# Kernel tuning notes

Hardware: AMD Instinct MI355X
Metric: run time of the kernel (lower is better)

The kernel has to match this reference:

```python
"""Hybrid bidirectional encoder trunk: interleaved chunked gMLP spatial-gating layers and FNet-style grouped Fourier mixing layers, each followed by a dense SwiGLU FFN.

Inputs:  x_prompt (BATCH, SEQ, D_MODEL), x_sample (DEC_BATCH, DEC_SEQ, D_MODEL), plus the shared weights.
Outputs: (y_prompt (BATCH, SEQ, D_MODEL), y_sample (DEC_BATCH, DEC_SEQ, D_MODEL)).
Layer i uses token mixer (i mod 2): 0 -> chunked gMLP spatial gating, 1 -> grouped 2-D Fourier mixing.
"""
import jax, jax.numpy as jnp
from jax import lax

D_MODEL = 4096
BATCH = 8
SEQ = 2048
DEPTH = 2
DEC_BATCH = 2
DEC_SEQ = 4096

N_MIXERS = 2
N_A_LAYERS = (DEPTH + 1) // 2
N_B_LAYERS = DEPTH // 2
CHUNK = 128
D_U = D_MODEL
A_HEADS = 32
A_HEAD_DIM = D_U // A_HEADS
B_GROUPS = 8
B_GROUP_DIM = D_MODEL // B_GROUPS
D_FF = -(-8 * D_MODEL // (3 * 256)) * 256
EPS = 1e-6


def rmsnorm(x, g):
    xf = x.astype(jnp.float32)
    r = lax.rsqrt(jnp.mean(xf * xf, axis=-1, keepdims=True) + EPS)
    return (xf * r * g.astype(jnp.float32)).astype(x.dtype)


def layernorm(x, g, b):
    xf = x.astype(jnp.float32)
    mu = jnp.mean(xf, axis=-1, keepdims=True)
    xc = xf - mu
    r = lax.rsqrt(jnp.mean(xc * xc, axis=-1, keepdims=True) + EPS)
    return (xc * r * g.astype(jnp.float32) + b.astype(jnp.float32)).astype(x.dtype)


def gmlp_mixer(h, w_in, ln_g, ln_b, w_s, b_s, w_out):
    B, S, _ = h.shape
    z = jax.nn.gelu(h @ w_in)
    u, v = jnp.split(z, 2, axis=-1)
    v = layernorm(v, ln_g, ln_b)
    v = v.reshape(B, S // CHUNK, CHUNK, A_HEADS, A_HEAD_DIM)
    s = jnp.einsum('hpq,bcqhd->bcphd', w_s, v) + jnp.transpose(b_s)[None, None, :, :, None]
    s = s.reshape(B, S, D_U)
    return (u * s) @ w_out


def fourier_mixer(h, w_out):
    B, S, D = h.shape
    hf = h.astype(jnp.float32).reshape(B, S, B_GROUPS, B_GROUP_DIM)
    y = jnp.fft.fft2(hf, axes=(1, 3), norm='ortho').real
    y = y.astype(h.dtype).reshape(B, S, D)
    return y @ w_out


def swiglu(h, w_gate, w_up, w_down):
    return (jax.nn.silu(h @ w_gate) * (h @ w_up)) @ w_down


def trunk(x, a_norm_g, a_w_in, a_ln_g, a_ln_b, a_w_s, a_b_s, a_w_out,
          b_norm_g, b_w_out, ffn_norm_g, ffn_w_gate, ffn_w_up, ffn_w_down, final_norm_g):
    for i in range(DEPTH):
        j = i // N_MIXERS
        if i % N_MIXERS == 0:
            x = x + gmlp_mixer(rmsnorm(x, a_norm_g[j]), a_w_in[j], a_ln_g[j], a_ln_b[j],
                               a_w_s[j], a_b_s[j], a_w_out[j])
        else:
            x = x + fourier_mixer(rmsnorm(x, b_norm_g[j]), b_w_out[j])
        x = x + swiglu(rmsnorm(x, ffn_norm_g[i]), ffn_w_gate[i], ffn_w_up[i], ffn_w_down[i])
    return rmsnorm(x, final_norm_g)


def setup_inputs(seed: int = 0) -> dict:
    key = jax.random.key(seed)
    ks = jax.random.split(key, 20)

    def nrm(k, shape, scale):
        return jax.random.normal(k, shape, jnp.float32) * scale

    return {
        "x_prompt": nrm(ks[0], (BATCH, SEQ, D_MODEL), 1.0),
        "x_sample": nrm(ks[1], (DEC_BATCH, DEC_SEQ, D_MODEL), 1.0),
        "a_norm_g": 1.0 + nrm(ks[2], (N_A_LAYERS, D_MODEL), 0.02),
        "a_w_in": nrm(ks[3], (N_A_LAYERS, D_MODEL, 2 * D_U), D_MODEL ** -0.5),
        "a_ln_g": 1.0 + nrm(ks[4], (N_A_LAYERS, D_U), 0.02),
        "a_ln_b": nrm(ks[5], (N_A_LAYERS, D_U), 0.02),
        "a_w_s": nrm(ks[6], (N_A_LAYERS, A_HEADS, CHUNK, CHUNK), CHUNK ** -0.5),
        "a_b_s": 1.0 + nrm(ks[7], (N_A_LAYERS, A_HEADS, CHUNK), 0.02),
        "a_w_out": nrm(ks[8], (N_A_LAYERS, D_U, D_MODEL), D_U ** -0.5),
        "b_norm_g": 1.0 + nrm(ks[9], (N_B_LAYERS, D_MODEL), 0.02),
        "b_w_out": nrm(ks[10], (N_B_LAYERS, D_MODEL, D_MODEL), D_MODEL ** -0.5),
        "ffn_norm_g": 1.0 + nrm(ks[11], (DEPTH, D_MODEL), 0.02),
        "ffn_w_gate": nrm(ks[12], (DEPTH, D_MODEL, D_FF), D_MODEL ** -0.5),
        "ffn_w_up": nrm(ks[13], (DEPTH, D_MODEL, D_FF), D_MODEL ** -0.5),
        "ffn_w_down": nrm(ks[14], (DEPTH, D_FF, D_MODEL), D_FF ** -0.5),
        "final_norm_g": 1.0 + nrm(ks[15], (D_MODEL,), 0.02),
    }


def reference(x_prompt, x_sample, a_norm_g, a_w_in, a_ln_g, a_ln_b, a_w_s, a_b_s, a_w_out,
              b_norm_g, b_w_out, ffn_norm_g, ffn_w_gate, ffn_w_up, ffn_w_down, final_norm_g):
    y_prompt = trunk(x_prompt, a_norm_g, a_w_in, a_ln_g, a_ln_b, a_w_s, a_b_s, a_w_out,
                     b_norm_g, b_w_out, ffn_norm_g, ffn_w_gate, ffn_w_up, ffn_w_down, final_norm_g)
    y_sample = trunk(x_sample, a_norm_g, a_w_in, a_ln_g, a_ln_b, a_w_s, a_b_s, a_w_out,
                     b_norm_g, b_w_out, ffn_norm_g, ffn_w_gate, ffn_w_up, ffn_w_down, final_norm_g)
    return (y_prompt, y_sample)
```

## Files before the change

### kernel.hip

```cpp
#include <hip/hip_runtime.h>
#include <cstdio>
#include <cstdint>

#ifndef MK_N_LAUNCHES
#define MK_N_LAUNCHES 1
#endif

namespace pg8 {
#define PG8_LAS __attribute__((address_space(3)))
typedef unsigned short bf16_t;
typedef short bf16x8 __attribute__((ext_vector_type(8)));
typedef float f32x4 __attribute__((ext_vector_type(4)));
typedef float f32x2 __attribute__((ext_vector_type(2)));
typedef unsigned u32x4 __attribute__((ext_vector_type(4)));
constexpr int BM = 256, BK = 64, HALF = 128, HTB = HALF * BK * 2  , STAGE_BYTES = 8 * HTB, NXCD = 8, WGM = 8;

__host__ __device__ __forceinline__ int lds_byte(int r, int c) { const int st = (r >> 4) * 2 + (c >> 5), rr = r & 15, cc = c & 31, ob = rr * 64 + cc * 2; return st * 1024 + (ob ^ (((ob >> 9) & 1) << 5)); }
__host__ __device__ __forceinline__ void stage_rc(int b, int& R, int& C) { const int st = b / 1024, sb = b % 1024, swz = sb ^ (((sb >> 9) & 1) << 5); R = (st >> 1) * 16 + swz / 64; C = (st & 1) * 32 + (swz % 64) / 2; }
__host__ __device__ __forceinline__ int perm32(int rho) { const int n = rho >> 4, i = rho & 15; return 8 * (i >> 2) + 4 * n + (i & 3); }

struct Unit { int pm, pn, aux; };
struct Gemm { const bf16_t* A; const bf16_t* Bt; int lda, ldb, K; size_t a_aux, b_aux; size_t a_tile, b_tile; int ksA, ksB; };

struct Order {
    int nM, nN, per, nwg, G, c;
    __device__ __forceinline__ void init(int nM_, int nN_, int nAux_, int G_, int c_) { nM = nM_; nN = nN_; per = nM_ * nN_; nwg = per * nAux_; G = G_; c = c_; }
    __device__ __forceinline__ bool next(int i, Unit& u) const {
        const long L = (long)i * G + c; if (L >= nwg) return false;
        int wgid = (int)L; { const int q = nwg / NXCD, r = nwg % NXCD, xcd = wgid % NXCD, off = wgid / NXCD; wgid = (xcd < r ? xcd * (q + 1) : r * (q + 1) + (xcd - r) * q) + off; }
        u.aux = wgid / per; const int w = wgid - u.aux * per;
        const int nig = WGM * nN, gid = w / nig, fm = gid * WGM, gsz = (nM - fm) < WGM ? (nM - fm) : WGM;
        u.pm = fm + ((w % nig) % gsz); u.pn = (w % nig) / gsz; return true;
    }
};

__device__ __forceinline__ unsigned cvt_pk_bf16(float lo, float hi) { unsigned r; asm volatile("v_cvt_pk_bf16_f32 %0, %1, %2" : "=v"(r) : "v"(lo), "v"(hi)); return r; }
__device__ __forceinline__ u32x4 pack8(const f32x4 v0, const f32x4 v1) { u32x4 w; w.x = cvt_pk_bf16(v0[0], v0[1]); w.y = cvt_pk_bf16(v0[2], v0[3]); w.z = cvt_pk_bf16(v1[0], v1[1]); w.w = cvt_pk_bf16(v1[2], v1[3]); return w; }
__device__ __forceinline__ f32x2 gelu_tanh_pk(f32x2 x) {
    const f32x2 x2 = x * x, u = x * (x2 * 0.0356774081f + 0.7978845608f), t = u * (-2.885390082f);
    f32x2 e; e.x = __builtin_amdgcn_exp2f(t.x); e.y = __builtin_amdgcn_exp2f(t.y);
    const f32x2 d = e + 1.0f; f32x2 r; r.x = __builtin_amdgcn_rcpf(d.x); r.y = __builtin_amdgcn_rcpf(d.y);
    return x * r;
}
__device__ __forceinline__ f32x4 gelu4(const f32x4 v) { const f32x2 a = gelu_tanh_pk((f32x2){v[0], v[1]}), b = gelu_tanh_pk((f32x2){v[2], v[3]}); return (f32x4){a.x, a.y, b.x, b.y}; }
__device__ __forceinline__ f32x2 swiglu_pk(f32x2 g, f32x2 u) {
    const f32x2 t = g * (-1.4426950409f); f32x2 e; e.x = __builtin_amdgcn_exp2f(t.x); e.y = __builtin_amdgcn_exp2f(t.y);
    const f32x2 d = e + 1.0f; f32x2 r; r.x = __builtin_amdgcn_rcpf(d.x); r.y = __builtin_amdgcn_rcpf(d.y);
    return g * r * u;
}
__device__ __forceinline__ f32x4 swiglu4(const f32x4 g, const f32x4 u) { const f32x2 a = swiglu_pk((f32x2){g[0], g[1]}, (f32x2){u[0], u[1]}), b = swiglu_pk((f32x2){g[2], g[3]}, (f32x2){u[2], u[3]}); return (f32x4){a.x, a.y, b.x, b.y}; }

struct EpiGelu {
    static constexpr bool PERM = true;
    bf16_t* O; int ldc;
    __device__ __forceinline__ void operator()(const f32x4 (&acc)[2][2][4][2], const Unit& u, int wr, int wc, int fr, int fq) const {
        const int row0 = u.pm * BM + wr * 64 + fr, col0 = u.pn * BM + wc * 32 + 8 * fq;
#pragma unroll
        for (int ai = 0; ai < 2; ++ai)
#pragma unroll
            for (int m = 0; m < 4; ++m) { bf16_t* rowp = O + (size_t)(row0 + ai * HALF + m * 16) * ldc + col0;
#pragma unroll
                for (int bj = 0; bj < 2; ++bj) *(u32x4*)(rowp + bj * HALF) = pack8(gelu4(acc[ai][bj][m][0]), gelu4(acc[ai][bj][m][1])); }
    }
};
struct EpiSwiglu {
    static constexpr bool PERM = true;
    bf16_t* O; int ldc;
    __device__ __forceinline__ void operator()(const f32x4 (&acc)[2][2][4][2], const Unit& u, int wr, int wc, int fr, int fq) const {
        const int row0 = u.pm * BM + wr * 64 + fr, col0 = u.pn * HALF + wc * 32 + 8 * fq;
#pragma unroll
        for (int ai = 0; ai < 2; ++ai)
#pragma unroll
            for (int m = 0; m < 4; ++m) { bf16_t* rowp = O + (size_t)(row0 + ai * HALF + m * 16) * ldc + col0;
                *(u32x4*)rowp = pack8(swiglu4(acc[ai][0][m][0], acc[ai][1][m][0]), swiglu4(acc[ai][0][m][1], acc[ai][1][m][1])); }
    }
};
struct EpiScale {
    static constexpr bool PERM = true;
    bf16_t* O; int ldc; float scale; int aux_rows;
    __device__ __forceinline__ void operator()(const f32x4 (&acc)[2][2][4][2], const Unit& u, int wr, int wc, int fr, int fq) const {
        const int row0 = u.aux * aux_rows + u.pm * BM + wr * 64 + fr, col0 = u.pn * BM + wc * 32 + 8 * fq;
#pragma unroll
        for (int ai = 0; ai < 2; ++ai)
#pragma unroll
            for (int m = 0; m < 4; ++m) { bf16_t* rowp = O + (size_t)(row0 + ai * HALF + m * 16) * ldc + col0;
#pragma unroll
                for (int bj = 0; bj < 2; ++bj) *(u32x4*)(rowp + bj * HALF) = pack8(acc[ai][bj][m][0] * scale, acc[ai][bj][m][1] * scale); }
    }
};
struct EpiRes {
    static constexpr bool PERM = false;
    const float* base0; const float* base1; int split_pm; float* out; int ldc;
    __device__ __forceinline__ void operator()(const f32x4 (&acc)[2][2][4][2], const Unit& u, int wr, int wc, int fr, int fq) const {
        const float* bp = (u.pm < split_pm) ? base0 + (size_t)u.pm * BM * ldc : base1 + (size_t)(u.pm - split_pm) * BM * ldc;
        float* op = out + (size_t)u.pm * BM * ldc;
        const int col0 = u.pn * BM + wc * 32 + 4 * fq;
#pragma unroll
        for (int ai = 0; ai < 2; ++ai)
#pragma unroll
            for (int m = 0; m < 4; ++m) { const size_t off = (size_t)(ai * HALF + wr * 64 + m * 16 + fr) * ldc + col0;
#pragma unroll
                for (int bj = 0; bj < 2; ++bj)
#pragma unroll
                    for (int n = 0; n < 2; ++n) { const f32x4 bs = *(const f32x4*)(bp + off + bj * HALF + n * 16); *(f32x4*)(op + off + bj * HALF + n * 16) = bs + acc[ai][bj][m][n]; }
                asm volatile("" ::: "memory"); }
    }
};
struct FoldGeom { int ntp, tpp, tps, kpp, kps, nbp; };
struct OrderFour {
    int ntile, nwg, G, c; FoldGeom fg;
    __device__ __forceinline__ void init(int ntile_, int ngrp, int G_, int c_, FoldGeom fg_) { ntile = ntile_; nwg = ntile_ * 2 * ngrp; G = G_; c = c_; fg = fg_; }
    __device__ __forceinline__ bool next(int i, Unit& u) const {
        const long L = (long)i * G + c; if (L >= nwg) return false;
        int wgid = (int)L; { const int q = nwg / NXCD, r = nwg % NXCD, xcd = wgid % NXCD, off = wgid / NXCD; wgid = (xcd < r ? xcd * (q + 1) : r * (q + 1) + (xcd - r) * q) + off; }
        const int per = ntile * 2; u.aux = wgid / per; const int w = wgid - u.aux * per, ft = w >> 1;
        const bool ho = (ft < fg.ntp) ? ((ft % fg.tpp) >= (fg.tpp + 1) / 2) : (((ft - fg.ntp) % fg.tps) >= (fg.tps + 1) / 2);
        u.pm = (w & 1) + (ho ? 2 : 0); u.pn = ft; return true;
    }
};
struct EpiFourA {
    static constexpr bool PERM = true;
    bf16_t* T; FoldGeom fg;
    __device__ __forceinline__ void operator()(const f32x4 (&acc)[2][2][4][2], const Unit& u, int wr, int wc, int fr, int fq) const {
        const int ft = u.pn; int KP, tt; size_t tb;
        if (ft < fg.ntp) { const int b = ft / fg.tpp; tt = ft - b * fg.tpp; KP = fg.kpp; tb = (size_t)b * 4096 * fg.kpp; }
        else { const int b = (ft - fg.ntp) / fg.tps; tt = (ft - fg.ntp) - b * fg.tps; KP = fg.kps; tb = (size_t)fg.nbp * 4096 * fg.kpp + (size_t)b * 4096 * fg.kps; }
        const int j0 = tt * BM + wc * 32 + 8 * fq, r0 = u.pm * BM + wr * 64 + fr;
        bf16_t* base = T + tb + j0;
#pragma unroll
        for (int ai = 0; ai < 2; ++ai)
#pragma unroll
            for (int m = 0; m < 4; ++m) { const int k2 = (r0 + ai * HALF + m * 16) & 511;
                bf16_t* p = base + (size_t)(u.aux * 512 + k2) * (size_t)KP;
#pragma unroll
                for (int bj = 0; bj < 2; ++bj) *(u32x4*)(p + bj * HALF) = pack8(acc[ai][bj][m][0], acc[ai][bj][m][1]); }
    }
};

template <class Epi, class Sched = Order, bool ALIGN_EPI = true>
__device__ __forceinline__ void gemm_phase(PG8_LAS unsigned char* lds, const Gemm g, const Sched& S, const Epi& E) {
    const int tid = threadIdx.x, wid = __builtin_amdgcn_readfirstlane(tid >> 6), lane = tid & 63, wr = wid >> 2, wc = wid & 3, fr = lane & 15, fq = lane >> 4;
    const int K = g.K, nt = K / BK;
    unsigned voffA[2], voffB[2];
#pragma unroll
    for (int i = 0; i < 2; ++i) { int R, C; stage_rc(tid * 16 + i * 8192, R, C); const int Rb = Epi::PERM ? ((R & ~31) + perm32(R & 31)) : R;
        voffA[i] = (unsigned)(R * g.lda + C) * 2u; voffB[i] = (unsigned)(Rb * g.ldb + C) * 2u; }
    const size_t ksA = (size_t)g.ksA, ksB = (size_t)g.ksB;
    const size_t hsA = (size_t)HALF * g.lda * 2, hsB = (size_t)HALF * g.ldb * 2;
    const unsigned ldsw = (unsigned)wid * 1024u;
    const int aoff = lds_byte(wr * 64 + fr, fq * 8), boff = lds_byte(wc * 32 + fr, fq * 8);
#define PG8_SA(b, h) (((b) * 2 + (h)) * HTB)
#define PG8_SB(b, h) ((4 + (b) * 2 + (h)) * HTB)
#define PG8_STAGE(bufoff, gbase, voff) do { _Pragma("unroll") for (int _i = 0; _i < 2; ++_i) \
        __builtin_amdgcn_global_load_lds((const unsigned*)((const char*)(gbase) + (voff)[_i]), (PG8_LAS unsigned*)(lds + (bufoff) + ldsw + _i * 8192), 16, 0, 0); } while (0)
#define PG8_LDA(dst, b, h) do { _Pragma("unroll") for (int m = 0; m < 4; ++m) _Pragma("unroll") for (int k = 0; k < 2; ++k) dst[m][k] = *(const PG8_LAS bf16x8*)(lds + PG8_SA(b, h) + aoff + m * 2048 + k * 1024); } while (0)
#define PG8_LDB(dst, b, h) do { _Pragma("unroll") for (int n = 0; n < 2; ++n) _Pragma("unroll") for (int k = 0; k < 2; ++k) dst[n][k] = *(const PG8_LAS bf16x8*)(lds + PG8_SB(b, h) + boff + n * 2048 + k * 1024); } while (0)
#define PG8_MMA(ai, bj, At, Bt) do { __builtin_amdgcn_s_setprio(1); _Pragma("unroll") for (int m = 0; m < 4; ++m) _Pragma("unroll") for (int n = 0; n < 2; ++n) _Pragma("unroll") for (int k = 0; k < 2; ++k) \
        acc[ai][bj][m][n] = __builtin_amdgcn_mfma_f32_16x16x32_bf16(Bt[n][k], At[m][k], acc[ai][bj][m][n], 0, 0, 0); __builtin_amdgcn_s_setprio(0); } while (0)
#define PG8_WAIT_V(n) asm volatile("s_waitcnt vmcnt(" #n ")" ::: "memory")
#define PG8_WAIT_L(n) asm volatile("s_waitcnt lgkmcnt(" #n ")" ::: "memory")
#define PG8_BAR __builtin_amdgcn_s_barrier()
#define PG8_SCHED __builtin_amdgcn_sched_barrier(0)
#define PG8_APTR(u) ((const char*)g.A + ((size_t)(u).pm * g.a_tile + (size_t)(u).aux * g.a_aux) * 2)
#define PG8_BPTR(u) ((const char*)g.Bt + ((size_t)(u).pn * g.b_tile + (size_t)(u).aux * g.b_aux) * 2)
    Unit cur, nxt; int ui = 0;
    if (!S.next(0, cur)) return;
    f32x4 acc[2][2][4][2];
#pragma unroll
    for (int a = 0; a < 2; ++a)
#pragma unroll
        for (int b = 0; b < 2; ++b)
#pragma unroll
            for (int m = 0; m < 4; ++m)
#pragma unroll
                for (int n = 0; n < 2; ++n) acc[a][b][m][n] = (f32x4){0.f, 0.f, 0.f, 0.f};
    bf16x8 At[4][2], B0[2][2], B1[2][2];
    const char* cA = PG8_APTR(cur); const char* cB = PG8_BPTR(cur);
    PG8_STAGE(PG8_SB(0, 0), cB, voffB); PG8_STAGE(PG8_SB(0, 1), cB + hsB, voffB); PG8_STAGE(PG8_SA(0, 0), cA, voffA); PG8_STAGE(PG8_SA(0, 1), cA + hsA, voffA);
    if (wr == 1) PG8_BAR;
    PG8_WAIT_V(2); PG8_BAR;
    PG8_STAGE(PG8_SB(1, 0), cB + ksB, voffB); PG8_STAGE(PG8_SA(1, 0), cA + ksA, voffA); PG8_STAGE(PG8_SB(1, 1), cB + hsB + ksB, voffB);
    PG8_WAIT_V(6); PG8_BAR;
    for (;;) {
        const bool has_next = S.next(ui + 1, nxt);
        const char* nA = has_next ? PG8_APTR(nxt) : cA; const char* nB = has_next ? PG8_BPTR(nxt) : cB;
        for (int t = 0; t < nt; t += 2) {
            const bool last = (t == nt - 2);
            const char* a1 = cA + (size_t)(t + 1) * ksA;
// ... 153 lines not shown
            XB_SPIN(xb_ld(&bar[XB_XGEN(b.x)]) == gen, bar);
            __builtin_amdgcn_fence(__ATOMIC_ACQUIRE, "agent");
            asm volatile("s_waitcnt vmcnt(0)" ::: "memory");
        }
    }
    __syncthreads();
}

struct Args { const float* in[16]; float* out; unsigned char* ws; int ph_lo, ph_hi; };
struct Frame {
    LAS unsigned char* lds;
    int tid, lane, wave, vcu, G;
};
__device__ __forceinline__ float wave_sum(float v) {
#pragma unroll
    for (int o = 1; o < 64; o <<= 1) v += __shfl_xor(v, o);
    return v;
}

__device__ __forceinline__ void p0_transpose_item(const float* W, int K, int N, bf16* WT, int mode, LAS bf16* scr, int item, int lane) {
    const int nblk = N / 64, kb = item / nblk, nb = item - kb * nblk, k0 = 64 * kb, n0 = 64 * nb;
    const int nq = lane & 15, kp = lane >> 4;
    const float* src = W + (size_t)(k0 + 2 * kp) * N + n0 + 4 * nq;
    f32x4 a[8], b[8];
#pragma unroll
    for (int j = 0; j < 8; ++j) { a[j] = *(const f32x4*)(src + (size_t)(8 * j) * N); b[j] = *(const f32x4*)(src + (size_t)(8 * j + 1) * N); }
#pragma unroll
    for (int j = 0; j < 8; ++j) {
#pragma unroll
        for (int i = 0; i < 4; ++i) *(LAS unsigned*)(scr + (4 * nq + i) * 72 + 8 * j + 2 * kp) = pk2(a[j][i], b[j][i]); }
    asm volatile("s_waitcnt lgkmcnt(0)" ::: "memory");
    const int c = lane & 7, nr = lane >> 3;
    const int drow0 = (mode == 0) ? n0 : ((n0 >> 7) * 256 + (n0 & 127) + (mode == 2 ? 128 : 0));
#pragma unroll
    for (int j = 0; j < 8; ++j) { const int n = nr + 8 * j; const v4u o = *(const LAS v4u*)(scr + n * 72 + 8 * c); const int dr = drow0 + n;
        *(v4u*)(WT + ((size_t)(dr >> 8) * (K >> 6) + (k0 >> 6)) * 16384 + (size_t)(dr & 255) * 64 + 8 * c) = o; }
    asm volatile("s_waitcnt lgkmcnt(0)" ::: "memory");
}

template <bool OUT_F32>
__device__ __forceinline__ void rmsnorm_rows(const Frame& F, const float* src0, const float* src1, int split_row, const float* g, bf16* outb, float* outf) {
    const int gw = F.vcu * NWAVES + F.wave, NGW = F.G * NWAVES;
    for (int m = gw; m < MT; m += NGW) {
        const float* xrow = (m < split_row) ? src0 + (size_t)m * DM : src1 + (size_t)(m - split_row) * DM;
        const f32x4* xr = (const f32x4*)xrow + F.lane;
        f32x4 v[16]; float s = 0.f;
#pragma unroll
        for (int j = 0; j < 16; ++j) { v[j] = xr[64 * j]; s += (v[j].x * v[j].x + v[j].y * v[j].y) + (v[j].z * v[j].z + v[j].w * v[j].w); }
        const float r = 1.0f / sqrtf(wave_sum(s) * (1.0f / DM) + EPS);
        const f32x4* gr = (const f32x4*)g + F.lane;
        if (OUT_F32) { f32x4* o = (f32x4*)(outf + (size_t)m * DM) + F.lane;
#pragma unroll
            for (int j = 0; j < 16; ++j) { const f32x4 gg = gr[64 * j]; o[64 * j] = v[j] * r * gg; } }
        else { v2u* o = (v2u*)(outb + (size_t)m * DM) + F.lane;
#pragma unroll
            for (int j = 0; j < 16; ++j) { const f32x4 gg = gr[64 * j]; const f32x4 y = v[j] * r * gg; v2u w; w.x = pk2(y.x, y.y); w.y = pk2(y.z, y.w); o[64 * j] = w; } }
    }
}

__device__ __forceinline__ void p0_prologue(const Frame& F, const Args& a) {
    unsigned char* ws = a.ws;
    LAS bf16* scr = (LAS bf16*)(F.lds + RING_OFF + F.wave * 16384);
    const int gw = F.vcu * NWAVES + F.wave, NGW = F.G * NWAVES;
    constexpr int I_IN = (DM / 64) * (2 * DM / 64), I_O = (DM / 64) * (DM / 64), I_GU = (DM / 64) * (DFF / 64), I_D = (DFF / 64) * (DM / 64);
    constexpr int NITEMS = I_IN + 2 * I_O + 4 * I_GU + 2 * I_D;
    for (int it = gw; it < NITEMS; it += NGW) {
        int r = it;
        if (r < I_IN) { p0_transpose_item(a.in[3], DM, 2 * DM, (bf16*)(ws + WS_WIN), 0, scr, r, F.lane); continue; } r -= I_IN;
        if (r < I_O) { p0_transpose_item(a.in[8], DM, DM, (bf16*)(ws + WS_WOA), 0, scr, r, F.lane); continue; } r -= I_O;
        if (r < I_O) { p0_transpose_item(a.in[10], DM, DM, (bf16*)(ws + WS_WOB), 0, scr, r, F.lane); continue; } r -= I_O;
        if (r < 4 * I_GU) { const int q = r / I_GU, l = q >> 1, up = q & 1; r -= q * I_GU;
            p0_transpose_item(a.in[up ? 13 : 12] + (size_t)l * DM * DFF, DM, DFF, (bf16*)(ws + WS_WGU + (size_t)l * WGU_BYTES), 1 + up, scr, r, F.lane); continue; } r -= 4 * I_GU;
        { const int l = r / I_D; r -= l * I_D; p0_transpose_item(a.in[14] + (size_t)l * DFF * DM, DFF, DM, (bf16*)(ws + WS_WD + (size_t)l * WD_BYTES), 0, scr, r, F.lane); }
    }
    const int gt = (F.vcu * NWAVES + F.wave) * 64 + F.lane, NGT = F.G * NWAVES * 64;
    for (int i = gt; i < NHEAD * CHUNK * CHUNK / 8; i += NGT) { const f32x4 x0 = ((const f32x4*)a.in[6])[2 * i], x1 = ((const f32x4*)a.in[6])[2 * i + 1];
        v4u o; o.x = pk2(x0.x, x0.y); o.y = pk2(x0.z, x0.w); o.z = pk2(x1.x, x1.y); o.w = pk2(x1.z, x1.w); ((v4u*)(ws + WS_WSB))[i] = o; }
    for (int i = gt; i < 1024 * 512 / 8; i += NGT) { const int r = i >> 6, c0 = (i & 63) * 8, k2 = r & 511, cs = r >> 9; float v[8];
#pragma unroll
        for (int j = 0; j < 8; ++j) { const int idx = (k2 * (c0 + j)) & 511; float sn, cn; sincospif((float)idx * (2.0f / 512.0f), &sn, &cn); v[j] = cs ? sn : cn; }
        v4u o; o.x = pk2(v[0], v[1]); o.y = pk2(v[2], v[3]); o.z = pk2(v[4], v[5]); o.w = pk2(v[6], v[7]); ((v4u*)(ws + WS_D512))[i] = o; }
#pragma unroll
    for (int which = 0; which < 2; ++which) {
        const int S = which ? S_S : S_P, KP = S + 256, kp8 = KP / 8; bf16* AD = (bf16*)(ws + (which ? WS_ADS : WS_ADP)); const float inv = 2.0f / (float)S;
        for (int i = gt; i < S * kp8; i += NGT) { const int k1 = i / kp8, k0 = (i - k1 * kp8) * 8; float v[8];
#pragma unroll
            for (int j = 0; j < 8; ++j) { const int k = k0 + j; int sidx; bool is_cos, zero = false;
                if (k <= S / 2) { sidx = k; is_cos = true; } else if (k < S / 2 + 256) { sidx = 0; is_cos = true; zero = true; } else { sidx = k - (S / 2 + 256) + 1; is_cos = false; zero = sidx > S / 2 - 1; }
                const int idx = (k1 * sidx) & (S - 1); float sn, cn; sincospif((float)idx * inv, &sn, &cn); v[j] = zero ? 0.0f : (is_cos ? cn : -sn); }
            v4u o; o.x = pk2(v[0], v[1]); o.y = pk2(v[2], v[3]); o.z = pk2(v[4], v[5]); o.w = pk2(v[6], v[7]);
            *(v4u*)(AD + (size_t)k1 * KP + k0) = o; }
    }
    rmsnorm_rows<false>(F, a.in[0], a.in[1], M_P, a.in[2], (bf16*)(ws + WS_XN), nullptr);
}

__device__ __forceinline__ void vstats_phase(const Frame& F, const Args& a) {
    const bf16* Z = (const bf16*)(a.ws + WS_BIG); float* STATS = (float*)(a.ws + WS_CTL) + CW_STATS;
    const int gw = F.vcu * NWAVES + F.wave, NGW = F.G * NWAVES, lane = F.lane;
    for (int m0 = gw; m0 < MT; m0 += 2 * NGW) {
        v4u raw[2][8]; float mean[2], rstd[2];
#pragma unroll
        for (int q = 0; q < 2; ++q) { const int m = m0 + q * NGW; const v4u* vr = (const v4u*)(Z + (size_t)(m < MT ? m : m0) * (2 * DM) + DM) + lane;
#pragma unroll
            for (int j = 0; j < 8; ++j) raw[q][j] = vr[64 * j]; }
#pragma unroll
        for (int q = 0; q < 2; ++q) { float s = 0.f;
#pragma unroll
            for (int j = 0; j < 8; ++j) s += (bf_lo(raw[q][j].x) + bf_hi(raw[q][j].x)) + (bf_lo(raw[q][j].y) + bf_hi(raw[q][j].y)) + (bf_lo(raw[q][j].z) + bf_hi(raw[q][j].z)) + (bf_lo(raw[q][j].w) + bf_hi(raw[q][j].w));
            mean[q] = wave_sum(s) * (1.0f / DM); }
#pragma unroll
        for (int q = 0; q < 2; ++q) { float s2 = 0.f;
#pragma unroll
            for (int j = 0; j < 8; ++j) {
#pragma unroll
                for (int e = 0; e < 4; ++e) { const float d0 = bf_lo(raw[q][j][e]) - mean[q], d1 = bf_hi(raw[q][j][e]) - mean[q]; s2 += d0 * d0 + d1 * d1; } }
            rstd[q] = 1.0f / sqrtf(wave_sum(s2) * (1.0f / DM) + EPS); }
#pragma unroll
        for (int q = 0; q < 2; ++q) { const int m = m0 + q * NGW; if (m < MT && lane == 0) { STATS[2 * m] = mean[q]; STATS[2 * m + 1] = rstd[q]; } }
    }
}
__device__ __forceinline__ void gate_phase(const Frame& F, const Args& a) {
    const bf16* Z = (const bf16*)(a.ws + WS_BIG); bf16* Gout = (bf16*)(a.ws + WS_XN); const bf16* WSB = (const bf16*)(a.ws + WS_WSB);
    const float* STATS = (const float*)(a.ws + WS_CTL) + CW_STATS;
    const float* ln_g = a.in[4]; const float* ln_b = a.in[5]; const float* b_s = a.in[7];
    constexpr int VP = 136, VT_BYTES = 128 * VP * 2;
    const int t = F.tid, lane = F.lane, w = F.wave, fr = lane & 15, fq = lane >> 4;
    const int q = t >> 2, cs = (t & 3) * 32, p = 16 * w + fr;
    for (int unit = F.vcu; unit < (MT / CHUNK) * 4; unit += F.G) {
        const int chunk = unit >> 2, hg = unit & 3, r0 = chunk * CHUNK;
        const float mean = STATS[2 * (r0 + q)], rstd = STATS[2 * (r0 + q) + 1];
        v4u raw[4];
        { const v4u* src = (const v4u*)(Z + (size_t)(r0 + q) * (2 * DM) + DM + (hg * 8) * HD + cs);
#pragma unroll
          for (int i = 0; i < 4; ++i) raw[i] = src[i]; }
#pragma unroll
        for (int hh = 0; hh < 8; ++hh) { const int h = hg * 8 + hh;
            LAS bf16* Vt = (LAS bf16*)(F.lds + RING_OFF + (hh & 1) * VT_BYTES);
            { const f32x4* gp = (const f32x4*)(ln_g + h * HD + cs); const f32x4* bp = (const f32x4*)(ln_b + h * HD + cs);
#pragma unroll
              for (int i = 0; i < 4; ++i) { const v4u rw = raw[i]; const f32x4 g0 = gp[2 * i], g1 = gp[2 * i + 1], b0 = bp[2 * i], b1 = bp[2 * i + 1];
                  float y[8];
                  y[0] = (bf_lo(rw.x) - mean) * rstd * g0.x + b0.x; y[1] = (bf_hi(rw.x) - mean) * rstd * g0.y + b0.y; y[2] = (bf_lo(rw.y) - mean) * rstd * g0.z + b0.z; y[3] = (bf_hi(rw.y) - mean) * rstd * g0.w + b0.w;
                  y[4] = (bf_lo(rw.z) - mean) * rstd * g1.x + b1.x; y[5] = (bf_hi(rw.z) - mean) * rstd * g1.y + b1.y; y[6] = (bf_lo(rw.w) - mean) * rstd * g1.z + b1.z; y[7] = (bf_hi(rw.w) - mean) * rstd * g1.w + b1.w;
#pragma unroll
                  for (int e = 0; e < 8; e += 2) { const unsigned pk = pk2(y[e], y[e + 1]); Vt[(cs + 8 * i + e) * VP + q] = (bf16)(pk & 0xffffu); Vt[(cs + 8 * i + e + 1) * VP + q] = (bf16)(pk >> 16); } } }
            if (hh < 7) { const v4u* src = (const v4u*)(Z + (size_t)(r0 + q) * (2 * DM) + DM + (h + 1) * HD + cs);
#pragma unroll
                for (int i = 0; i < 4; ++i) raw[i] = src[i]; }
            bf16x8 af[4];
#pragma unroll
            for (int ks = 0; ks < 4; ++ks) af[ks] = *(const bf16x8*)(WSB + ((size_t)h * CHUNK + p) * CHUNK + 32 * ks + 8 * fq);
            v2u uu[8];
#pragma unroll
            for (int ct = 0; ct < 8; ++ct) uu[ct] = *(const v2u*)(Z + (size_t)(r0 + p) * (2 * DM) + h * HD + 16 * ct + 4 * fq);
            const float bias = b_s[h * CHUNK + p];
            __syncthreads();
#pragma unroll
            for (int ct = 0; ct < 8; ++ct) { f32x4 acc = (f32x4){0.f, 0.f, 0.f, 0.f};
#pragma unroll
                for (int ks = 0; ks < 4; ++ks) { const bf16x8 bfr = *(const LAS bf16x8*)(Vt + (16 * ct + fr) * VP + 32 * ks + 8 * fq); acc = __builtin_amdgcn_mfma_f32_16x16x32_bf16(bfr, af[ks], acc, 0, 0, 0); }
                v2u o; o.x = pk2(bf_lo(uu[ct].x) * (acc[0] + bias), bf_hi(uu[ct].x) * (acc[1] + bias)); o.y = pk2(bf_lo(uu[ct].y) * (acc[2] + bias), bf_hi(uu[ct].y) * (acc[3] + bias));
                *(v2u*)(Gout + (size_t)(r0 + p) * DM + h * HD + 16 * ct + 4 * fq) = o; }
        }
        __syncthreads();
    }
}

__device__ __forceinline__ void fold_norm_phase(const Frame& F, const float* x, const float* g, bf16* FOLD) {
    const int gw = F.vcu * NWAVES + F.wave, NGW = F.G * NWAVES;
    constexpr int IT_P = S_P / 2 + 1, IT_S = S_S / 2 + 1, NIT = NB_P * IT_P + NB_S * IT_S;
    const f32x4* gr = (const f32x4*)g + F.lane;
    for (int it = gw; it < NIT; it += NGW) {
        int b, s, S, KP; size_t tok0, frow0;
        if (it < NB_P * IT_P) { b = it / IT_P; s = it - b * IT_P; S = S_P; KP = KP_P; tok0 = (size_t)b * S_P; frow0 = (size_t)b * KP_P; }
        else { const int r = it - NB_P * IT_P; b = r / IT_S; s = r - b * IT_S; S = S_S; KP = KP_S; tok0 = (size_t)M_P + (size_t)b * S_S; frow0 = (size_t)NB_P * KP_P + (size_t)b * KP_S; }
        const bool single = (s == 0) || (s == S / 2);
        const f32x4* xa = (const f32x4*)(x + (tok0 + s) * DM) + F.lane; const f32x4* xb = (const f32x4*)(x + (tok0 + (single ? s : S - s)) * DM) + F.lane;
        f32x4 va[16], vb[16]; float sa = 0.f, sb = 0.f;
#pragma unroll
        for (int j = 0; j < 16; ++j) { va[j] = xa[64 * j]; vb[j] = xb[64 * j]; sa += (va[j].x * va[j].x + va[j].y * va[j].y) + (va[j].z * va[j].z + va[j].w * va[j].w); sb += (vb[j].x * vb[j].x + vb[j].y * vb[j].y) + (vb[j].z * vb[j].z + vb[j].w * vb[j].w); }
        const float ra = 1.0f / sqrtf(wave_sum(sa) * (1.0f / DM) + EPS), rb = single ? 0.0f : 1.0f / sqrtf(wave_sum(sb) * (1.0f / DM) + EPS);
        v2u* oe = (v2u*)(FOLD + (frow0 + s) * DM) + F.lane; v2u* oo = (v2u*)(FOLD + (frow0 + S / 2 + 256 + (s - 1)) * DM) + F.lane;
#pragma unroll
        for (int j = 0; j < 16; ++j) { const f32x4 gg = gr[64 * j]; const f32x4 ya = va[j] * ra * gg, yb = vb[j] * rb * gg; const f32x4 he = ya + yb, ho = ya - yb;
            v2u w; w.x = pk2(he.x, he.y); w.y = pk2(he.z, he.w); oe[64 * j] = w;
            if (!single) { v2u q; q.x = pk2(ho.x, ho.y); q.y = pk2(ho.z, ho.w); oo[64 * j] = q; } }
    }
    for (int it = gw; it < (NB_P + NB_S) * 256; it += NGW) { const int bb = it >> 8, k = it & 255; int S; size_t frow0;
        if (bb < NB_P) { S = S_P; frow0 = (size_t)bb * KP_P; } else { S = S_S; frow0 = (size_t)NB_P * KP_P + (size_t)(bb - NB_P) * KP_S; }
        const size_t row = frow0 + (k < 255 ? (size_t)(S / 2 + 1 + k) : (size_t)(S + 255));
        v2u* o = (v2u*)(FOLD + row * DM) + F.lane; v2u z; z.x = 0u; z.y = 0u;
#pragma unroll
        for (int j = 0; j < 16; ++j) o[64 * j] = z; }
}

__global__ void __launch_bounds__(NWAVES * 64, 2) mega_fwd(Args args) {
    extern __shared__ __attribute__((aligned(16))) unsigned char lds_raw[];
    Frame F;
    F.lds = (LAS unsigned char*)lds_raw;
    F.tid = threadIdx.x; F.lane = F.tid & 63; F.wave = __builtin_amdgcn_readfirstlane(F.tid >> 6);
    F.G = gridDim.x; { const int bx = blockIdx.x; F.vcu = (F.G % 8 == 0) ? (bx % 8) * (F.G / 8) + bx / 8 : bx; }
    unsigned char* ws = args.ws;
    gu32* ctl = (gu32*)(ws + WS_CTL);
    volatile LAS unsigned* MISC = (volatile LAS unsigned*)(F.lds + MISC_OFF);
    for (int u = F.tid; u < (LDS_BYTES - LDSCTL_OFF) / 4; u += NWAVES * 64) ((LAS unsigned*)(F.lds + LDSCTL_OFF))[u] = 0u;
    __syncthreads();
    XcdBarrier bar; bar.bar = (unsigned*)(ctl + CW_BAR); bar.x = 0; bar.st = nullptr;
    if (N_LAUNCHES == 1) bar = xcd_barrier_post((unsigned*)(ctl + CW_BAR), MISC + 8);
    const int lo = args.ph_lo, hi = args.ph_hi;
#define IN(k) (lo <= (k) && (k) < hi)
#define SEAM(k) do { if (IN(k) && IN((k) + 1)) xcd_barrier(bar); } while (0)
    LAS unsigned char* ring = F.lds + RING_OFF;
    const int bx = (int)blockIdx.x;
    bf16* XN = (bf16*)(ws + WS_XN); bf16* BIG = (bf16*)(ws + WS_BIG);
    const float* xp = args.in[0]; const float* xs = args.in[1];

    if (IN(0)) { p0_prologue(F, args); } SEAM(0);
    if (IN(1)) { pg8::Gemm g{XN, (const bf16*)(ws + WS_WIN), DM, 64, DM, 0, 0, (size_t)256 * DM, (size_t)256 * DM, 128, 32768}; pg8::Order S; S.init(MT / 256, 2 * DM / 256, 1, F.G, bx);
        pg8::EpiGelu E{BIG, 2 * DM}; pg8::gemm_phase<pg8::EpiGelu>(ring, g, S, E); } SEAM(1);
    if (IN(2)) { vstats_phase(F, args); xcd_barrier(bar); gate_phase(F, args); } SEAM(2);
    if (IN(3)) { pg8::Gemm g{XN, (const bf16*)(ws + WS_WOA), DM, 64, DM, 0, 0, (size_t)256 * DM, (size_t)256 * DM, 128, 32768}; pg8::Order S; S.init(MT / 256, DM / 256, 1, F.G, bx);
        pg8::EpiRes E{xp, xs, M_P / 256, args.out, DM}; pg8::gemm_phase<pg8::EpiRes>(ring, g, S, E); } SEAM(3);
    if (IN(4)) { rmsnorm_rows<false>(F, args.out, args.out, MT, args.in[11], XN, nullptr); } SEAM(4);
    if (IN(5)) { pg8::Gemm g{XN, (const bf16*)(ws + WS_WGU), DM, 64, DM, 0, 0, (size_t)256 * DM, (size_t)256 * DM, 128, 32768}; pg8::Order S; S.init(MT / 256, 2 * DFF / 256, 1, F.G, bx);
        pg8::EpiSwiglu E{BIG, DFF}; pg8::gemm_phase<pg8::EpiSwiglu>(ring, g, S, E); } SEAM(5);
    if (IN(6)) { pg8::Gemm g{BIG, (const bf16*)(ws + WS_WD), DFF, 64, DFF, 0, 0, (size_t)256 * DFF, (size_t)256 * DFF, 128, 32768}; pg8::Order S; S.init(MT / 256, DM / 256, 1, F.G, bx);
        pg8::EpiRes E{args.out, args.out, 1 << 30, args.out, DM}; pg8::gemm_phase<pg8::EpiRes>(ring, g, S, E); } SEAM(6);
    bf16* FOLD = BIG; bf16* TB = (bf16*)(ws + WS_BIG + BIG_T_OFF);
    const pg8::FoldGeom fgeo{NB_P * FT_P, FT_P, FT_S, KP_P, KP_S, NB_P};
    if (IN(7)) { fold_norm_phase(F, args.out, args.in[9], FOLD); } SEAM(7);
    if (IN(8)) { pg8::Gemm g{(const bf16*)(ws + WS_D512), FOLD, GD, DM, GD, 0, (size_t)GD, (size_t)256 * GD, (size_t)256 * DM, 128, 128}; pg8::OrderFour S; S.init(NFT, NGRP, F.G, bx, fgeo);
        pg8::EpiFourA E{TB, fgeo}; pg8::gemm_phase<pg8::EpiFourA, pg8::OrderFour>(ring, g, S, E); } SEAM(8);
    if (IN(9)) {
        { pg8::Gemm g{(const bf16*)(ws + WS_ADP), TB, KP_P, KP_P, KP_P, 0, (size_t)DM * KP_P, (size_t)256 * KP_P, (size_t)256 * KP_P, 128, 128}; pg8::Order S; S.init(S_P / 256, DM / 256, NB_P, F.G, bx);
          pg8::EpiScale E{XN, DM, 0.0009765625f  , S_P}; pg8::gemm_phase<pg8::EpiScale>(ring, g, S, E); }
        { pg8::Gemm g{(const bf16*)(ws + WS_ADS), TB + (size_t)NB_P * DM * KP_P, KP_S, KP_S, KP_S, 0, (size_t)DM * KP_S, (size_t)256 * KP_S, (size_t)256 * KP_S, 128, 128}; pg8::Order S; S.init(S_S / 256, DM / 256, NB_S, F.G, bx);
          pg8::EpiScale E{XN + (size_t)M_P * DM, DM, 0.00069053396600248784f  , S_S}; pg8::gemm_phase<pg8::EpiScale>(ring, g, S, E); }
    } SEAM(9);
    if (IN(10)) { pg8::Gemm g{XN, (const bf16*)(ws + WS_WOB), DM, 64, DM, 0, 0, (size_t)256 * DM, (size_t)256 * DM, 128, 32768}; pg8::Order S; S.init(MT / 256, DM / 256, 1, F.G, bx);
        pg8::EpiRes E{args.out, args.out, 1 << 30, args.out, DM}; pg8::gemm_phase<pg8::EpiRes>(ring, g, S, E); } SEAM(10);
    if (IN(11)) { rmsnorm_rows<false>(F, args.out, args.out, MT, args.in[11] + DM, XN, nullptr); } SEAM(11);
    if (IN(12)) { pg8::Gemm g{XN, (const bf16*)(ws + WS_WGU + WGU_BYTES), DM, 64, DM, 0, 0, (size_t)256 * DM, (size_t)256 * DM, 128, 32768}; pg8::Order S; S.init(MT / 256, 2 * DFF / 256, 1, F.G, bx);
        pg8::EpiSwiglu E{BIG, DFF}; pg8::gemm_phase<pg8::EpiSwiglu>(ring, g, S, E); } SEAM(12);
    if (IN(13)) { pg8::Gemm g{BIG, (const bf16*)(ws + WS_WD + WD_BYTES), DFF, 64, DFF, 0, 0, (size_t)256 * DFF, (size_t)256 * DFF, 128, 32768}; pg8::Order S; S.init(MT / 256, DM / 256, 1, F.G, bx);
        pg8::EpiRes E{args.out, args.out, 1 << 30, args.out, DM}; pg8::gemm_phase<pg8::EpiRes>(ring, g, S, E); } SEAM(13);
    if (IN(14)) {
        rmsnorm_rows<true>(F, args.out, args.out, MT, args.in[15], nullptr, args.out);
        if (N_LAUNCHES == 1 && __hip_atomic_load((unsigned*)(ctl + CW_BAR) + XB_TMO, RLX_AGENT) != 0u) {
            const int gw = F.vcu * NWAVES + F.wave, NGW = F.G * NWAVES; const float q = __builtin_nanf("");
            for (int m = gw; m < MT; m += NGW) { f32x4* o = (f32x4*)(args.out + (size_t)m * DM) + F.lane;
#pragma unroll
                for (int j = 0; j < 16; ++j) o[64 * j] = (f32x4){q, q, q, q}; } }
    }
#undef IN
#undef SEAM
}

extern "C" void kernel_launch(void* const* d_in, const int* in_sizes, int n_in, void* d_out, int out_size, void* d_ws, size_t ws_size, hipStream_t stream) {
    static int grid = 0;
    if (grid == 0) {
        if (n_in != 16 || in_sizes[0] != M_P * DM || in_sizes[1] != M_S * DM || out_size != MT * DM || ws_size < WS_END) {
            fprintf(stderr, "kernel_launch: unexpected shapes (n_in %d, out %d, ws %zu, need %zu); nothing launched\n", n_in, out_size, ws_size, (size_t)WS_END); grid = -1; return; }
        int dev = 0, cus = 0, per_cu = 0;
        if (hipGetDevice(&dev) != hipSuccess || hipDeviceGetAttribute(&cus, hipDeviceAttributeMultiprocessorCount, dev) != hipSuccess) { grid = -1; return; }
        if (hipFuncSetAttribute((const void*)mega_fwd, hipFuncAttributeMaxDynamicSharedMemorySize, LDS_BYTES) != hipSuccess) { fprintf(stderr, "kernel_launch: hipFuncSetAttribute failed\n"); grid = -1; return; }
        if (hipOccupancyMaxActiveBlocksPerMultiprocessor(&per_cu, (const void*)mega_fwd, NWAVES * 64, LDS_BYTES) != hipSuccess || per_cu < 1)
            fprintf(stderr, "kernel_launch: note: occupancy query reports %d workgroups per CU\n", per_cu);
        (void)hipGetLastError();
        grid = cus;
    }
    if (grid < 0) return;
    if (hipMemsetAsync((char*)d_ws + WS_CTL, 0, CTL_ZERO_BYTES, stream) != hipSuccess) return;
    Args a{};
    for (int i = 0; i < 16; ++i) a.in[i] = (const float*)d_in[i];
    a.out = (float*)d_out; a.ws = (unsigned char*)d_ws;
    for (int li = 0; li < N_LAUNCHES; ++li) {
        a.ph_lo = (N_LAUNCHES == 1) ? 0 : li; a.ph_hi = (N_LAUNCHES == 1) ? N_PHASES : li + 1;
        hipLaunchKernelGGL(mega_fwd, dim3(grid), dim3(NWAVES * 64), LDS_BYTES, stream, a);
        const hipError_t le = hipPeekAtLastError();
        if (le != hipSuccess) { fprintf(stderr, "kernel_launch: launch %d failed: %s\n", li, hipGetErrorName(le)); break; }
    }
}
```

Measured before the change: 14.81 ms.

## Store bf16 GEMM activation operands in 256x64 tiled layout

Adds a tiled-offset helper that writes activations (normed XN, gated output, SwiGLU intermediate, fold buffer, Fourier intermediates and DFT matrices) as contiguous 256x64 tiles instead of row-major. The GEMM A-operand strides change so each K-step tile load reads one contiguous 32 KB block, the same way the pre-tiled weights are already read. The aim is fewer scattered row accesses and better cache-line and TLB locality on A loads. The cost is strided, scattered stores in every epilogue and normalization writer, and every producer and consumer must agree on the layout.

After: 14.69 ms. Within noise of the previous version (-0.8%).

```diff
diff --git a/kernel.hip b/kernel.hip
--- a/kernel.hip
+++ b/kernel.hip
@@ -18,6 +18,8 @@
 __host__ __device__ __forceinline__ int lds_byte(int r, int c) { const int st = (r >> 4) * 2 + (c >> 5), rr = r & 15, cc = c & 31, ob = rr * 64 + cc * 2; return st * 1024 + (ob ^ (((ob >> 9) & 1) << 5)); }
 __host__ __device__ __forceinline__ void stage_rc(int b, int& R, int& C) { const int st = b / 1024, sb = b % 1024, swz = sb ^ (((sb >> 9) & 1) << 5); R = (st >> 1) * 16 + swz / 64; C = (st & 1) * 32 + (swz % 64) / 2; }
 __host__ __device__ __forceinline__ int perm32(int rho) { const int n = rho >> 4, i = rho & 15; return 8 * (i >> 2) + 4 * n + (i & 3); }
+
+__host__ __device__ __forceinline__ size_t toff(int r, int c, int kt) { return ((size_t)(r >> 8) * kt + (c >> 6)) * 16384 + (size_t)(r & 255) * 64 + (c & 63); }
 
 struct Unit { int pm, pn, aux; };
 struct Gemm { const bf16_t* A; const bf16_t* Bt; int lda, ldb, K; size_t a_aux, b_aux; size_t a_tile, b_tile; int ksA, ksB; };
@@ -71,7 +73,7 @@
 #pragma unroll
         for (int ai = 0; ai < 2; ++ai)
 #pragma unroll
-            for (int m = 0; m < 4; ++m) { bf16_t* rowp = O + (size_t)(row0 + ai * HALF + m * 16) * ldc + col0;
+            for (int m = 0; m < 4; ++m) { bf16_t* rowp = O + toff(row0 + ai * HALF + m * 16, col0, ldc >> 6);
                 *(u32x4*)rowp = pack8(swiglu4(acc[ai][0][m][0], acc[ai][1][m][0]), swiglu4(acc[ai][0][m][1], acc[ai][1][m][1])); }
     }
 };
@@ -83,9 +85,9 @@
 #pragma unroll
         for (int ai = 0; ai < 2; ++ai)
 #pragma unroll
-            for (int m = 0; m < 4; ++m) { bf16_t* rowp = O + (size_t)(row0 + ai * HALF + m * 16) * ldc + col0;
-#pragma unroll
-                for (int bj = 0; bj < 2; ++bj) *(u32x4*)(rowp + bj * HALF) = pack8(acc[ai][bj][m][0] * scale, acc[ai][bj][m][1] * scale); }
+            for (int m = 0; m < 4; ++m) {
+#pragma unroll
+                for (int bj = 0; bj < 2; ++bj) *(u32x4*)(O + toff(row0 + ai * HALF + m * 16, col0 + bj * HALF, ldc >> 6)) = pack8(acc[ai][bj][m][0] * scale, acc[ai][bj][m][1] * scale); }
     }
 };
 struct EpiRes {
@@ -126,14 +128,13 @@
         if (ft < fg.ntp) { const int b = ft / fg.tpp; tt = ft - b * fg.tpp; KP = fg.kpp; tb = (size_t)b * 4096 * fg.kpp; }
         else { const int b = (ft - fg.ntp) / fg.tps; tt = (ft - fg.ntp) - b * fg.tps; KP = fg.kps; tb = (size_t)fg.nbp * 4096 * fg.kpp + (size_t)b * 4096 * fg.kps; }
         const int j0 = tt * BM + wc * 32 + 8 * fq, r0 = u.pm * BM + wr * 64 + fr;
-        bf16_t* base = T + tb + j0;
+        bf16_t* base = T + tb;
 #pragma unroll
         for (int ai = 0; ai < 2; ++ai)
 #pragma unroll
-            for (int m = 0; m < 4; ++m) { const int k2 = (r0 + ai * HALF + m * 16) & 511;
-                bf16_t* p = base + (size_t)(u.aux * 512 + k2) * (size_t)KP;
-#pragma unroll
-                for (int bj = 0; bj < 2; ++bj) *(u32x4*)(p + bj * HALF) = pack8(acc[ai][bj][m][0], acc[ai][bj][m][1]); }
+            for (int m = 0; m < 4; ++m) { const int ch = u.aux * 512 + ((r0 + ai * HALF + m * 16) & 511);
+#pragma unroll
+                for (int bj = 0; bj < 2; ++bj) *(u32x4*)(base + toff(ch, j0 + bj * HALF, KP >> 6)) = pack8(acc[ai][bj][m][0], acc[ai][bj][m][1]); }
     }
 };
 
@@ -393,9 +394,9 @@
         if (OUT_F32) { f32x4* o = (f32x4*)(outf + (size_t)m * DM) + F.lane;
 #pragma unroll
             for (int j = 0; j < 16; ++j) { const f32x4 gg = gr[64 * j]; o[64 * j] = v[j] * r * gg; } }
-        else { v2u* o = (v2u*)(outb + (size_t)m * DM) + F.lane;
-#pragma unroll
-            for (int j = 0; j < 16; ++j) { const f32x4 gg = gr[64 * j]; const f32x4 y = v[j] * r * gg; v2u w; w.x = pk2(y.x, y.y); w.y = pk2(y.z, y.w); o[64 * j] = w; } }
+        else {
+#pragma unroll
+            for (int j = 0; j < 16; ++j) { const f32x4 gg = gr[64 * j]; const f32x4 y = v[j] * r * gg; v2u w; w.x = pk2(y.x, y.y); w.y = pk2(y.z, y.w); *(v2u*)(outb + pg8::toff(m, 4 * F.lane + 256 * j, DM / 64)) = w; } }
     }
 }
 
@@ -430,7 +431,7 @@
                 if (k <= S / 2) { sidx = k; is_cos = true; } else if (k < S / 2 + 256) { sidx = 0; is_cos = true; zero = true; } else { sidx = k - (S / 2 + 256) + 1; is_cos = false; zero = sidx > S / 2 - 1; }
                 const int idx = (k1 * sidx) & (S - 1); float sn, cn; sincospif((float)idx * inv, &sn, &cn); v[j] = zero ? 0.0f : (is_cos ? cn : -sn); }
             v4u o; o.x = pk2(v[0], v[1]); o.y = pk2(v[2], v[3]); o.z = pk2(v[4], v[5]); o.w = pk2(v[6], v[7]);
-            *(v4u*)(AD + (size_t)k1 * KP + k0) = o; }
+            *(v4u*)(AD + pg8::toff(k1, k0, KP >> 6)) = o; }
     }
     rmsnorm_rows<false>(F, a.in[0], a.in[1], M_P, a.in[2], (bf16*)(ws + WS_XN), nullptr);
 }
@@ -501,7 +502,7 @@
 #pragma unroll
                 for (int ks = 0; ks < 4; ++ks) { const bf16x8 bfr = *(const LAS bf16x8*)(Vt + (16 * ct + fr) * VP + 32 * ks + 8 * fq); acc = __builtin_amdgcn_mfma_f32_16x16x32_bf16(bfr, af[ks], acc, 0, 0, 0); }
                 v2u o; o.x = pk2(bf_lo(uu[ct].x) * (acc[0] + bias), bf_hi(uu[ct].x) * (acc[1] + bias)); o.y = pk2(bf_lo(uu[ct].y) * (acc[2] + bias), bf_hi(uu[ct].y) * (acc[3] + bias));
-                *(v2u*)(Gout + (size_t)(r0 + p) * DM + h * HD + 16 * ct + 4 * fq) = o; }
+                *(v2u*)(Gout + pg8::toff(r0 + p, h * HD + 16 * ct + 4 * fq, DM / 64)) = o; }
         }
         __syncthreads();
     }
@@ -521,18 +522,18 @@
 #pragma unroll
         for (int j = 0; j < 16; ++j) { va[j] = xa[64 * j]; vb[j] = xb[64 * j]; sa += (va[j].x * va[j].x + va[j].y * va[j].y) + (va[j].z * va[j].z + va[j].w * va[j].w); sb += (vb[j].x * vb[j].x + vb[j].y * vb[j].y) + (vb[j].z * vb[j].z + vb[j].w * vb[j].w); }
         const float ra = 1.0f / sqrtf(wave_sum(sa) * (1.0f / DM) + EPS), rb = single ? 0.0f : 1.0f / sqrtf(wave_sum(sb) * (1.0f / DM) + EPS);
-        v2u* oe = (v2u*)(FOLD + (frow0 + s) * DM) + F.lane; v2u* oo = (v2u*)(FOLD + (frow0 + S / 2 + 256 + (s - 1)) * DM) + F.lane;
+        const int re = (int)(frow0 + s), ro = (int)(frow0 + S / 2 + 256 + (s - 1));
 #pragma unroll
         for (int j = 0; j < 16; ++j) { const f32x4 gg = gr[64 * j]; const f32x4 ya = va[j] * ra * gg, yb = vb[j] * rb * gg; const f32x4 he = ya + yb, ho = ya - yb;
-            v2u w; w.x = pk2(he.x, he.y); w.y = pk2(he.z, he.w); oe[64 * j] = w;
-            if (!single) { v2u q; q.x = pk2(ho.x, ho.y); q.y = pk2(ho.z, ho.w); oo[64 * j] = q; } }
+            v2u w; w.x = pk2(he.x, he.y); w.y = pk2(he.z, he.w); *(v2u*)(FOLD + pg8::toff(re, 4 * F.lane + 256 * j, DM / 64)) = w;
+            if (!single) { v2u q; q.x = pk2(ho.x, ho.y); q.y = pk2(ho.z, ho.w); *(v2u*)(FOLD + pg8::toff(ro, 4 * F.lane + 256 * j, DM / 64)) = q; } }
     }
     for (int it = gw; it < (NB_P + NB_S) * 256; it += NGW) { const int bb = it >> 8, k = it & 255; int S; size_t frow0;
         if (bb < NB_P) { S = S_P; frow0 = (size_t)bb * KP_P; } else { S = S_S; frow0 = (size_t)NB_P * KP_P + (size_t)(bb - NB_P) * KP_S; }
         const size_t row = frow0 + (k < 255 ? (size_t)(S / 2 + 1 + k) : (size_t)(S + 255));
-        v2u* o = (v2u*)(FOLD + row * DM) + F.lane; v2u z; z.x = 0u; z.y = 0u;
-#pragma unroll
-        for (int j = 0; j < 16; ++j) o[64 * j] = z; }
+        v2u z; z.x = 0u; z.y = 0u;
+#pragma unroll
+        for (int j = 0; j < 16; ++j) *(v2u*)(FOLD + pg8::toff((int)row, 4 * F.lane + 256 * j, DM / 64)) = z; }
 }
 
 __global__ void __launch_bounds__(NWAVES * 64, 2) mega_fwd(Args args) {
@@ -557,33 +558,33 @@
     const float* xp = args.in[0]; const float* xs = args.in[1];
 
     if (IN(0)) { p0_prologue(F, args); } SEAM(0);
-    if (IN(1)) { pg8::Gemm g{XN, (const bf16*)(ws + WS_WIN), DM, 64, DM, 0, 0, (size_t)256 * DM, (size_t)256 * DM, 128, 32768}; pg8::Order S; S.init(MT / 256, 2 * DM / 256, 1, F.G, bx);
+    if (IN(1)) { pg8::Gemm g{XN, (const bf16*)(ws + WS_WIN), 64, 64, DM, 0, 0, (size_t)256 * DM, (size_t)256 * DM, 32768, 32768}; pg8::Order S; S.init(MT / 256, 2 * DM / 256, 1, F.G, bx);
         pg8::EpiGelu E{BIG, 2 * DM}; pg8::gemm_phase<pg8::EpiGelu>(ring, g, S, E); } SEAM(1);
     if (IN(2)) { vstats_phase(F, args); xcd_barrier(bar); gate_phase(F, args); } SEAM(2);
-    if (IN(3)) { pg8::Gemm g{XN, (const bf16*)(ws + WS_WOA), DM, 64, DM, 0, 0, (size_t)256 * DM, (size_t)256 * DM, 128, 32768}; pg8::Order S; S.init(MT / 256, DM / 256, 1, F.G, bx);
+    if (IN(3)) { pg8::Gemm g{XN, (const bf16*)(ws + WS_WOA), 64, 64, DM, 0, 0, (size_t)256 * DM, (size_t)256 * DM, 32768, 32768}; pg8::Order S; S.init(MT / 256, DM / 256, 1, F.G, bx);
         pg8::EpiRes E{xp, xs, M_P / 256, args.out, DM}; pg8::gemm_phase<pg8::EpiRes>(ring, g, S, E); } SEAM(3);
     if (IN(4)) { rmsnorm_rows<false>(F, args.out, args.out, MT, args.in[11], XN, nullptr); } SEAM(4);
-    if (IN(5)) { pg8::Gemm g{XN, (const bf16*)(ws + WS_WGU), DM, 64, DM, 0, 0, (size_t)256 * DM, (size_t)256 * DM, 128, 32768}; pg8::Order S; S.init(MT / 256, 2 * DFF / 256, 1, F.G, bx);
+    if (IN(5)) { pg8::Gemm g{XN, (const bf16*)(ws + WS_WGU), 64, 64, DM, 0, 0, (size_t)256 * DM, (size_t)256 * DM, 32768, 32768}; pg8::Order S; S.init(MT / 256, 2 * DFF / 256, 1, F.G, bx);
         pg8::EpiSwiglu E{BIG, DFF}; pg8::gemm_phase<pg8::EpiSwiglu>(ring, g, S, E); } SEAM(5);
-    if (IN(6)) { pg8::Gemm g{BIG, (const bf16*)(ws + WS_WD), DFF, 64, DFF, 0, 0, (size_t)256 * DFF, (size_t)256 * DFF, 128, 32768}; pg8::Order S; S.init(MT / 256, DM / 256, 1, F.G, bx);
+    if (IN(6)) { pg8::Gemm g{BIG, (const bf16*)(ws + WS_WD), 64, 64, DFF, 0, 0, (size_t)256 * DFF, (size_t)256 * DFF, 32768, 32768}; pg8::Order S; S.init(MT / 256, DM / 256, 1, F.G, bx);
         pg8::EpiRes E{args.out, args.out, 1 << 30, args.out, DM}; pg8::gemm_phase<pg8::EpiRes>(ring, g, S, E); } SEAM(6);
     bf16* FOLD = BIG; bf16* TB = (bf16*)(ws + WS_BIG + BIG_T_OFF);
     const pg8::FoldGeom fgeo{NB_P * FT_P, FT_P, FT_S, KP_P, KP_S, NB_P};
     if (IN(7)) { fold_norm_phase(F, args.out, args.in[9], FOLD); } SEAM(7);
-    if (IN(8)) { pg8::Gemm g{(const bf16*)(ws + WS_D512), FOLD, GD, DM, GD, 0, (size_t)GD, (size_t)256 * GD, (size_t)256 * DM, 128, 128}; pg8::OrderFour S; S.init(NFT, NGRP, F.G, bx, fgeo);
+    if (IN(8)) { pg8::Gemm g{(const bf16*)(ws + WS_D512), FOLD, GD, 64, GD, 0, (size_t)8 * 16384, (size_t)256 * GD, (size_t)256 * DM, 128, 32768}; pg8::OrderFour S; S.init(NFT, NGRP, F.G, bx, fgeo);
         pg8::EpiFourA E{TB, fgeo}; pg8::gemm_phase<pg8::EpiFourA, pg8::OrderFour>(ring, g, S, E); } SEAM(8);
     if (IN(9)) {
-        { pg8::Gemm g{(const bf16*)(ws + WS_ADP), TB, KP_P, KP_P, KP_P, 0, (size_t)DM * KP_P, (size_t)256 * KP_P, (size_t)256 * KP_P, 128, 128}; pg8::Order S; S.init(S_P / 256, DM / 256, NB_P, F.G, bx);
+        { pg8::Gemm g{(const bf16*)(ws + WS_ADP), TB, 64, 64, KP_P, 0, (size_t)DM * KP_P, (size_t)256 * KP_P, (size_t)256 * KP_P, 32768, 32768}; pg8::Order S; S.init(S_P / 256, DM / 256, NB_P, F.G, bx);
           pg8::EpiScale E{XN, DM, 0.0009765625f  , S_P}; pg8::gemm_phase<pg8::EpiScale>(ring, g, S, E); }
-        { pg8::Gemm g{(const bf16*)(ws + WS_ADS), TB + (size_t)NB_P * DM * KP_P, KP_S, KP_S, KP_S, 0, (size_t)DM * KP_S, (size_t)256 * KP_S, (size_t)256 * KP_S, 128, 128}; pg8::Order S; S.init(S_S / 256, DM / 256, NB_S, F.G, bx);
+        { pg8::Gemm g{(const bf16*)(ws + WS_ADS), TB + (size_t)NB_P * DM * KP_P, 64, 64, KP_S, 0, (size_t)DM * KP_S, (size_t)256 * KP_S, (size_t)256 * KP_S, 32768, 32768}; pg8::Order S; S.init(S_S / 256, DM / 256, NB_S, F.G, bx);
           pg8::EpiScale E{XN + (size_t)M_P * DM, DM, 0.00069053396600248784f  , S_S}; pg8::gemm_phase<pg8::EpiScale>(ring, g, S, E); }
     } SEAM(9);
-    if (IN(10)) { pg8::Gemm g{XN, (const bf16*)(ws + WS_WOB), DM, 64, DM, 0, 0, (size_t)256 * DM, (size_t)256 * DM, 128, 32768}; pg8::Order S; S.init(MT / 256, DM / 256, 1, F.G, bx);
+    if (IN(10)) { pg8::Gemm g{XN, (const bf16*)(ws + WS_WOB), 64, 64, DM, 0, 0, (size_t)256 * DM, (size_t)256 * DM, 32768, 32768}; pg8::Order S; S.init(MT / 256, DM / 256, 1, F.G, bx);
         pg8::EpiRes E{args.out, args.out, 1 << 30, args.out, DM}; pg8::gemm_phase<pg8::EpiRes>(ring, g, S, E); } SEAM(10);
     if (IN(11)) { rmsnorm_rows<false>(F, args.out, args.out, MT, args.in[11] + DM, XN, nullptr); } SEAM(11);
-    if (IN(12)) { pg8::Gemm g{XN, (const bf16*)(ws + WS_WGU + WGU_BYTES), DM, 64, DM, 0, 0, (size_t)256 * DM, (size_t)256 * DM, 128, 32768}; pg8::Order S; S.init(MT / 256, 2 * DFF / 256, 1, F.G, bx);
+    if (IN(12)) { pg8::Gemm g{XN, (const bf16*)(ws + WS_WGU + WGU_BYTES), 64, 64, DM, 0, 0, (size_t)256 * DM, (size_t)256 * DM, 32768, 32768}; pg8::Order S; S.init(MT / 256, 2 * DFF / 256, 1, F.G, bx);
         pg8::EpiSwiglu E{BIG, DFF}; pg8::gemm_phase<pg8::EpiSwiglu>(ring, g, S, E); } SEAM(12);
-    if (IN(13)) { pg8::Gemm g{BIG, (const bf16*)(ws + WS_WD + WD_BYTES), DFF, 64, DFF, 0, 0, (size_t)256 * DFF, (size_t)256 * DFF, 128, 32768}; pg8::Order S; S.init(MT / 256, DM / 256, 1, F.G, bx);
+    if (IN(13)) { pg8::Gemm g{BIG, (const bf16*)(ws + WS_WD + WD_BYTES), 64, 64, DFF, 0, 0, (size_t)256 * DFF, (size_t)256 * DFF, 32768, 32768}; pg8::Order S; S.init(MT / 256, DM / 256, 1, F.G, bx);
         pg8::EpiRes E{args.out, args.out, 1 << 30, args.out, DM}; pg8::gemm_phase<pg8::EpiRes>(ring, g, S, E); } SEAM(13);
     if (IN(14)) {
         rmsnorm_rows<true>(F, args.out, args.out, MT, args.in[15], nullptr, args.out);
```
